# Optimization experiments

Measured on AMD Instinct MI355X. Metric: run time of the kernel, lower is better.

Reference implementation:

```python
import jax, jax.numpy as jnp
from jax import lax
import numpy as np

D_MODEL = 2048
BATCH = 4
SEQ = 4096
DEPTH = 1

MLSTM_HEADS = 4
MLSTM_DK = 256
MLSTM_DV = 256
MLSTM_CONV = 4
MLSTM_CHUNK = 64
RWKV_HEADS = 16
RWKV_HEAD = 64
RWKV_WIDTH = RWKV_HEADS * RWKV_HEAD
W_LORA = 96
A_LORA = 96
G_LORA = 256
PEER_HEADS = 8
N_KEYS = 128
N_EXPERTS = N_KEYS * N_KEYS
PEER_TOPK = 16
D_KEY = 256
EXPERT_BLOCK = 128
RMS_EPS = 1e-6
GN_EPS = 64e-5
L2_EPS = 1e-12

MLSTM_QK = MLSTM_HEADS * MLSTM_DK
MLSTM_V = MLSTM_HEADS * MLSTM_DV
MLSTM_COLS = 2 * MLSTM_QK + 2 * MLSTM_V + 2 * MLSTM_HEADS
RWKV_COLS = 3 * RWKV_WIDTH + W_LORA + A_LORA + G_LORA
GATE_COLS = 2 * D_MODEL
D_IN = MLSTM_COLS + RWKV_COLS + GATE_COLS


def rms_norm(x, gain):
    xf = x.astype(jnp.float32)
    y = xf * lax.rsqrt(jnp.mean(xf * xf, axis=-1, keepdims=True) + RMS_EPS)
    return (y * gain.astype(jnp.float32)).astype(x.dtype)


def split_columns(p, sizes):
    offsets = np.cumsum(np.array(sizes))[:-1].tolist()
    return jnp.split(p, offsets, axis=-1)


def token_shift(p):
    return jnp.pad(p, ((0, 0), (1, 0), (0, 0)))[:, :-1]


def causal_depthwise_conv(p, w):
    K, C = w.shape
    return lax.conv_general_dilated(
        p, w[:, None, :].astype(p.dtype), window_strides=(1,), padding=[(K - 1, 0)],
        dimension_numbers=('NWC', 'WIO', 'NWC'), feature_group_count=C)


def mlstm_chunkwise(q, k, v, ig, lf):
    B, H, T, DK = q.shape
    DV = v.shape[-1]
    L = MLSTM_CHUNK
    NC = T // L
    q = q * DK ** -0.5
    causal = jnp.tril(jnp.ones((L, L), dtype=bool))

    def chunks(t):
        return jnp.moveaxis(t.reshape(B, H, NC, L, *t.shape[3:]), 2, 0)

    def step(carry, xs):
        C, n, m = carry
        qc, kc, vc, igc, lfc = xs
        b = jnp.cumsum(lfc, axis=-1)
        dmat = b[..., :, None] - b[..., None, :] + igc[..., None, :]
        dmat = jnp.where(causal, dmat, -jnp.inf)
        inter = b + m[..., None]
        m_t = jnp.maximum(inter, jnp.max(dmat, axis=-1))
        s = jnp.einsum('bhtd,bhsd->bhts', qc, kc) * jnp.exp(dmat - m_t[..., None])
        w_inter = jnp.exp(inter - m_t)
        num = (jnp.einsum('bhts,bhsv->bhtv', s, vc)
               + w_inter[..., None] * jnp.einsum('bhtd,bhdv->bhtv', qc, C))
        den = jnp.sum(s, axis=-1) + w_inter * jnp.einsum('bhtd,bhd->bht', qc, n)
        h = num / jnp.maximum(jnp.abs(den), jnp.exp(-m_t))[..., None]
        g_end = b[..., -1:] - b + igc
        m_new = jnp.maximum(b[..., -1] + m, jnp.max(g_end, axis=-1))
        decay = jnp.exp(b[..., -1] + m - m_new)
        ws = jnp.exp(g_end - m_new[..., None])
        C_new = decay[..., None, None] * C + jnp.einsum('bhsd,bhsv->bhdv', kc * ws[..., None], vc)
        n_new = decay[..., None] * n + jnp.einsum('bhsd,bhs->bhd', kc, ws)
        return (C_new, n_new, m_new), h

    init = (jnp.zeros((B, H, DK, DV), jnp.float32),
            jnp.zeros((B, H, DK), jnp.float32),
            jnp.zeros((B, H), jnp.float32))
    _, h = lax.scan(step, init, tuple(chunks(t) for t in (q, k, v, ig, lf)))
    return jnp.moveaxis(h, 0, 2).reshape(B, H, T, DV)


def mlstm_branch(p, conv_w, b_i, b_f):
    B, T, _ = p.shape
    qk, v, o, i_pre, f_pre = split_columns(p, (2 * MLSTM_QK, MLSTM_V, MLSTM_V, MLSTM_HEADS, MLSTM_HEADS))
    qk = jax.nn.silu(causal_depthwise_conv(qk, conv_w))
    q, k = jnp.split(qk, 2, axis=-1)

    def heads(t):
        return t.reshape(B, T, MLSTM_HEADS, -1).transpose(0, 2, 1, 3).astype(jnp.float32)

    ig = (i_pre + b_i).astype(jnp.float32).transpose(0, 2, 1)
    lf = jax.nn.log_sigmoid((f_pre + b_f).astype(jnp.float32)).transpose(0, 2, 1)
    h = mlstm_chunkwise(heads(q), heads(k), heads(v), ig, lf)
    h = h.transpose(0, 2, 1, 3).reshape(B, T, MLSTM_V).astype(p.dtype)
    return jax.nn.sigmoid(o) * h


def wkv7_scan(r, decay, k, v, aa, bb):
    B, T, H, N = r.shape
    xs = tuple(jnp.moveaxis(t, 1, 0) for t in (r, decay, k, v, aa, bb))

    def step(S, inp):
        r_t, w_t, k_t, v_t, a_t, b_t = inp
        sa = jnp.einsum('bhvk,bhk->bhv', S, a_t)
        S = (S * w_t[:, :, None, :] + sa[..., None] * b_t[:, :, None, :]
             + v_t[..., None] * k_t[:, :, None, :])
        return S, jnp.einsum('bhvk,bhk->bhv', S, r_t)

    _, y = lax.scan(step, jnp.zeros((B, H, N, N), jnp.float32), xs)
    return jnp.moveaxis(y, 0, 1)


def rwkv7_branch(p, mu, w0, w2, a0, a2, g2, k_k, k_a, r_k, ln_w, ln_b):
    B, T, _ = p.shape
    p = p + (token_shift(p) - p) * mu
    r, k, v, wl, al, gl = split_columns(p, (RWKV_WIDTH, RWKV_WIDTH, RWKV_WIDTH, W_LORA, A_LORA, G_LORA))
    w = -jax.nn.softplus(-(w0 + jnp.tanh(wl) @ w2).astype(jnp.float32)) - 0.5
    decay = jnp.exp(-jnp.exp(w))
    a = jax.nn.sigmoid((a0 + al @ a2).astype(jnp.float32))
    g = jax.nn.sigmoid(gl) @ g2

    def heads(t):
        return t.astype(jnp.float32).reshape(B, T, RWKV_HEADS, RWKV_HEAD)

    kk = heads(k * k_k)
    kk = kk / jnp.maximum(jnp.sqrt(jnp.sum(kk * kk, axis=-1, keepdims=True)), L2_EPS)
    k = k.astype(jnp.float32) * (1.0 + (a - 1.0) * k_a)
    rh, kh, vh = heads(r), heads(k), heads(v)
    y = wkv7_scan(rh, heads(decay), kh, vh, -kk, kk * heads(a))
    mean = jnp.mean(y, axis=-1, keepdims=True)
    var = jnp.mean(jnp.square(y - mean), axis=-1, keepdims=True)
    y = ((y - mean) * lax.rsqrt(var + GN_EPS)).reshape(B, T, RWKV_WIDTH)
    y = y * ln_w.astype(jnp.float32) + ln_b.astype(jnp.float32)
    bonus = jnp.sum(rh * kh * r_k.astype(jnp.float32), axis=-1, keepdims=True) * vh
    y = y + bonus.reshape(B, T, RWKV_WIDTH)
    return y.astype(p.dtype) * g


def peer_ffn(xn, w_query, sub_keys, expert_u, expert_v):
    B, T, D = xn.shape
    NT = B * T
    xt = xn.reshape(NT, D)
    q = (xt @ w_query).reshape(NT, PEER_HEADS, 2, D_KEY // 2).astype(jnp.float32)
    s = jnp.einsum('nhpd,pkd->nhpk', q, sub_keys.astype(jnp.float32))
    v1, i1 = lax.top_k(s[:, :, 0], PEER_TOPK)
    v2, i2 = lax.top_k(s[:, :, 1], PEER_TOPK)
    cand = (v1[..., :, None] + v2[..., None, :]).reshape(NT, PEER_HEADS, PEER_TOPK * PEER_TOPK)
    best, ci = lax.top_k(cand, PEER_TOPK)
    e1 = jnp.take_along_axis(i1, ci // PEER_TOPK, axis=-1)
    e2 = jnp.take_along_axis(i2, ci % PEER_TOPK, axis=-1)
    idx = e1 * N_KEYS + e2
    gate = jax.nn.softmax(best, axis=-1)
    NB = NT // EXPERT_BLOCK
    HK = PEER_HEADS * PEER_TOPK
    xb = xt.reshape(NB, EXPERT_BLOCK, D)
    ib = idx.reshape(NB, EXPERT_BLOCK, HK)
    gb = gate.reshape(NB, EXPERT_BLOCK, HK)

    def block(args):
        xc, ic, gc = args
        act = jax.nn.gelu(jnp.einsum('cd,ced->ce', xc, expert_u[ic]), approximate=False)
        return jnp.einsum('ce,ced->cd', (gc * act).astype(xc.dtype), expert_v[ic])

    return lax.map(block, (xb, ib, gb)).reshape(B, T, D)


def setup_inputs(seed: int = 0) -> dict:
    key = jax.random.key(seed)
    ks = jax.random.split(key, 32)
    L = DEPTH

    def nrm(k, shape, scale):
        return jax.random.normal(k, shape, jnp.float32) * scale

    return {
        "x": nrm(ks[0], (BATCH, SEQ, D_MODEL), 1.0),
        "norm_mix_gain": 1.0 + nrm(ks[1], (L, D_MODEL), 0.05),
        "w_in": nrm(ks[2], (L, D_MODEL, D_IN), D_MODEL ** -0.5),
        "mlstm_conv": nrm(ks[3], (L, MLSTM_CONV, 2 * MLSTM_QK), MLSTM_CONV ** -0.5),
        "mlstm_b_i": nrm(ks[4], (L, MLSTM_HEADS), 0.1),
        "mlstm_b_f": jnp.linspace(3.0, 6.0, MLSTM_HEADS, dtype=jnp.float32)[None] + nrm(ks[5], (L, MLSTM_HEADS), 0.1),
        "rwkv_mu": jax.random.uniform(ks[6], (L, RWKV_COLS), jnp.float32),
        "rwkv_w0": nrm(ks[7], (L, RWKV_WIDTH), 0.5),
        "rwkv_w2": nrm(ks[8], (L, W_LORA, RWKV_WIDTH), W_LORA ** -0.5),
        "rwkv_a0": nrm(ks[9], (L, RWKV_WIDTH), 0.1),
        "rwkv_a2": nrm(ks[10], (L, A_LORA, RWKV_WIDTH), A_LORA ** -0.5),
        "rwkv_g2": nrm(ks[11], (L, G_LORA, RWKV_WIDTH), G_LORA ** -0.5),
        "rwkv_k_k": 0.85 + nrm(ks[12], (L, RWKV_WIDTH), 0.1),
        "rwkv_k_a": 1.0 + nrm(ks[13], (L, RWKV_WIDTH), 0.1),
        "rwkv_r_k": nrm(ks[14], (L, RWKV_HEADS, RWKV_HEAD), 0.1),
        "rwkv_ln_w": 1.0 + nrm(ks[15], (L, RWKV_WIDTH), 0.05),
        "rwkv_ln_b": nrm(ks[16], (L, RWKV_WIDTH), 0.01),
        "proj_mlstm": nrm(ks[17], (L, MLSTM_V, D_MODEL), MLSTM_V ** -0.5),
        "proj_rwkv": nrm(ks[18], (L, RWKV_WIDTH, D_MODEL), RWKV_WIDTH ** -0.5),
        "w_out": nrm(ks[19], (L, D_MODEL, D_MODEL), D_MODEL ** -0.5),
        "norm_ffn_gain": 1.0 + nrm(ks[20], (L, D_MODEL), 0.05),
        "peer_w_query": nrm(ks[21], (L, D_MODEL, PEER_HEADS * D_KEY), D_MODEL ** -0.5),
        "peer_sub_keys": nrm(ks[22], (L, 2, N_KEYS, D_KEY // 2), (D_KEY // 2) ** -0.5),
        "peer_u": nrm(ks[23], (L, N_EXPERTS, D_MODEL), D_MODEL ** -0.5),
        "peer_v": nrm(ks[24], (L, N_EXPERTS, D_MODEL), 0.5 * PEER_HEADS ** -0.5),
        "norm_final_gain": 1.0 + nrm(ks[25], (D_MODEL,), 0.05),
    }


def reference(x, norm_mix_gain, w_in, mlstm_conv, mlstm_b_i, mlstm_b_f, rwkv_mu, rwkv_w0, rwkv_w2,
              rwkv_a0, rwkv_a2, rwkv_g2, rwkv_k_k, rwkv_k_a, rwkv_r_k, rwkv_ln_w, rwkv_ln_b,
              proj_mlstm, proj_rwkv, w_out, norm_ffn_gain, peer_w_query, peer_sub_keys,
              peer_u, peer_v, norm_final_gain):
    h = x
    for l in range(DEPTH):
        xn = rms_norm(h, norm_mix_gain[l])
        p = xn @ w_in[l]
        p_m, p_r, p_g = split_columns(p, (MLSTM_COLS, RWKV_COLS, GATE_COLS))
        y_m = mlstm_branch(p_m, mlstm_conv[l], mlstm_b_i[l], mlstm_b_f[l])
        y_r = rwkv7_branch(p_r, rwkv_mu[l], rwkv_w0[l], rwkv_w2[l], rwkv_a0[l], rwkv_a2[l],
                           rwkv_g2[l], rwkv_k_k[l], rwkv_k_a[l], rwkv_r_k[l], rwkv_ln_w[l], rwkv_ln_b[l])
        g_m, g_r = jnp.split(jax.nn.sigmoid(p_g), 2, axis=-1)
        mixed = g_m * (y_m @ proj_mlstm[l]) + g_r * (y_r @ proj_rwkv[l])
        h = h + mixed @ w_out[l]
        h = h + peer_ffn(rms_norm(h, norm_ffn_gain[l]), peer_w_query[l], peer_sub_keys[l],
                         peer_u[l], peer_v[l])
    return rms_norm(h, norm_final_gain)
```

## Files before the change

### kernel.hip

```cpp
#include <hip/hip_runtime.h>
#include <hip/hip_cooperative_groups.h>
#include <cstdio>
namespace cg = cooperative_groups;

#define LAS __attribute__((address_space(3)))
typedef unsigned short bf16_t;
typedef short bf16x8 __attribute__((ext_vector_type(8)));
typedef float f32x4 __attribute__((ext_vector_type(4)));
typedef unsigned u32x4 __attribute__((ext_vector_type(4)));
typedef unsigned u32x2 __attribute__((ext_vector_type(2)));

constexpr int NT = 16384, SEQ = 4096, DM = 2048;
constexpr int LDPM = 4096, LDPR = 3584, LDPG = 4096, N1 = 11776;
constexpr size_t MiB = 1024ull * 1024ull;
constexpr size_t OFF_PM = 0, OFF_PR = 128 * MiB, OFF_PG = 240 * MiB, OFF_XN = 368 * MiB, OFF_WINT = 432 * MiB, OFF_WTS = 478 * MiB;
constexpr size_t OFF_PMT = OFF_WTS, OFF_PRT = OFF_WTS + 4 * MiB, OFF_WOT = OFF_WTS + 8 * MiB, OFF_WQT = OFF_WTS + 16 * MiB, OFF_WAT = OFF_WTS + 24 * MiB,
                 OFF_G2T = OFF_WTS + 25 * MiB, OFF_SUBK = OFF_WTS + 25 * MiB + 512 * 1024, WS_NEED = OFF_WTS + 26 * MiB;
constexpr size_t OFF_QC = OFF_XN, OFF_KC = OFF_XN + 32 * MiB, OFF_YR = OFF_WINT, OFF_Q = OFF_XN, OFF_XN2 = OFF_PR, OFF_PU = OFF_PM, OFF_PV = OFF_PM + 2048, OFF_SUBBAR = OFF_SUBK + 192 * 1024, OFF_XBAR = OFF_SUBBAR + 256,
                 OFF_SCU = OFF_SUBK + 64 * 1024, OFF_SCV = OFF_SCU + 64 * 1024;
constexpr size_t DO_WLOG = 0, DO_AG = 32 * MiB, DO_GG = 64 * MiB, DO_ALORA = 96 * MiB, DO_GB = 112 * MiB, DO_GA = DO_GB + 256 * 1024, DO_GW = DO_GA + 256 * 1024;
constexpr int LDS_BYTES = 150528;
#define XCD_BAR_WORDS 3456

struct KP {
// ... 373 lines not shown
#define RW_STEP(O, s) do { \
            f32x2_t pa = S2[0] * lo2(O.a0); f32x2_t py = S2[0] * lo2(O.q0); \
            pa = fma2(S2[1], hi2(O.a0), pa); py = fma2(S2[1], hi2(O.q0), py); pa = fma2(S2[2], lo2(O.a1), pa); py = fma2(S2[2], lo2(O.q1), py); \
            pa = fma2(S2[3], hi2(O.a1), pa); py = fma2(S2[3], hi2(O.q1), py); \
            float sa = pa.x + pa.y, yy = py.x + py.y; \
            sa += dppf<0xB1>(sa); yy += dppf<0xB1>(yy); sa += dppf<0x4E>(sa); yy += dppf<0x4E>(yy); sa += dppf<0x141>(sa); yy += dppf<0x141>(yy); \
            const f32x2_t sa2 = (f32x2_t){sa, sa}, vv2 = (f32x2_t){O.v, O.v}; \
            S2[0] = fma2(S2[0], lo2(O.w0), fma2(vv2, lo2(O.k0), sa2 * lo2(O.b0))); S2[1] = fma2(S2[1], hi2(O.w0), fma2(vv2, hi2(O.k0), sa2 * hi2(O.b0))); \
            S2[2] = fma2(S2[2], lo2(O.w1), fma2(vv2, lo2(O.k1), sa2 * lo2(O.b1))); S2[3] = fma2(S2[3], hi2(O.w1), fma2(vv2, hi2(O.k1), sa2 * hi2(O.b1))); \
            if ((tid0 & 7) == 0) yb[(s) * 32 + rowl] = yy + sa * O.br + O.v * O.kr; } while (0)
            RwOps o0, o1;
            RW_LD(o0, 0);
#pragma unroll 1
            for (int s = 0; s < 32; s += 2) {
                RW_LD(o1, s + 1);
                RW_STEP(o0, s);
                { const int sn = (s + 2 < 32) ? s + 2 : 31; RW_LD(o0, sn); }
                RW_STEP(o1, s + 1);
            }
#undef RW_LD
#undef RW_STEP
            __syncthreads();
        }
    } else {
        const int ht = tid0 - 256, tt = ht >> 3, cg8 = (ht & 7) * 8, ch = h * 64 + cg8;
        float mur[8], muk[8], muv[8], kkc[8], kac[8], rkc[8];
#pragma unroll
        for (int e = 0; e < 8; ++e) { mur[e] = p.mu[ch + e]; muk[e] = p.mu[1024 + ch + e]; muv[e] = p.mu[2048 + ch + e]; kkc[e] = p.k_k[ch + e]; kac[e] = p.k_a[ch + e]; rkc[e] = p.r_k[ch + e]; }
        for (int c = -1; c < 128; ++c) {
            if (c >= 1) {
                const LAS float* yb = (const LAS float*)(lds + ((c - 1) & 1) * BUFB + 49408);
                const int r4 = (ht & 7) * 4; const f32x4 y4 = *(const LAS f32x4*)(yb + tt * 32 + r4);
                u32x2 ov; ov.x = cvt_pk_bf16(y4[0], y4[1]); ov.y = cvt_pk_bf16(y4[2], y4[3]);
                *(u32x2*)(YRAW + (tokbase + (size_t)(c - 1) * 32 + tt) * 1024 + h * 64 + 32 * half + r4) = ov;
            }
            if (c + 1 < 128) {
                const int cn = c + 1, t = cn * 32 + tt; const size_t tok = tokbase + t;
                LAS float* bp = (LAS float*)(lds + (cn & 1) * BUFB);
                const bf16_t* pr_ = PR + tok * LDPR + ch;
                const u32x4 r4 = *(const u32x4*)pr_, k4 = *(const u32x4*)(pr_ + 1024), v4 = *(const u32x4*)(pr_ + 2048);
                u32x4 pr4 = (u32x4){0u, 0u, 0u, 0u}, pk4 = pr4, pv4 = pr4;
                if (t > 0) { pr4 = *(const u32x4*)(pr_ - LDPR); pk4 = *(const u32x4*)(pr_ - LDPR + 1024); pv4 = *(const u32x4*)(pr_ - LDPR + 2048); }
                const u32x4 w4 = *(const u32x4*)(WLOG + tok * 1024 + ch), a4 = *(const u32x4*)(AG + tok * 1024 + ch);
                float r[8], k[8], v[8], kk[8], av[8], dec[8];
                float n2 = 0.f;
#pragma unroll
                for (int e = 0; e < 8; ++e) {
                    const float rc = bfel(r4, e), kc = bfel(k4, e), vc = bfel(v4, e);
                    r[e] = rc + (bfel(pr4, e) - rc) * mur[e]; k[e] = kc + (bfel(pk4, e) - kc) * muk[e]; v[e] = vc + (bfel(pv4, e) - vc) * muv[e];
                    kk[e] = k[e] * kkc[e]; n2 += kk[e] * kk[e]; av[e] = bfel(a4, e); dec[e] = __expf(bfel(w4, e));
                }
                n2 = red8(n2);
                const float inv = 1.f / fmaxf(sqrtf(n2), 1e-12f);
                float br = 0.f, kr = 0.f, bon = 0.f;
                f32x4 oa[2], ob[2], ow[2], ok[2], oq[2], ovv[2];
#pragma unroll
                for (int e = 0; e < 8; ++e) {
                    const float kn = kk[e] * inv, k3 = k[e] * (1.f + (av[e] - 1.f) * kac[e]), bb = kn * av[e];
                    oa[e >> 2][e & 3] = -kn; ob[e >> 2][e & 3] = bb; ow[e >> 2][e & 3] = dec[e]; ok[e >> 2][e & 3] = k3; oq[e >> 2][e & 3] = dec[e] * r[e]; ovv[e >> 2][e & 3] = v[e];
                    br += bb * r[e]; kr += k3 * r[e]; bon += r[e] * k3 * rkc[e];
                }
                br = red8(br); kr = red8(kr); bon = red8(bon);
                LAS float* q_ = bp + tt * 64 + cg8;
#pragma unroll
                for (int i = 0; i < 2; ++i) { *(LAS f32x4*)(q_ + 4 * i) = oa[i]; *(LAS f32x4*)(q_ + 2048 + 4 * i) = ob[i]; *(LAS f32x4*)(q_ + 4096 + 4 * i) = ow[i]; *(LAS f32x4*)(q_ + 6144 + 4 * i) = ok[i];
                    *(LAS f32x4*)(q_ + 8192 + 4 * i) = oq[i]; *(LAS f32x4*)(q_ + 10240 + 4 * i) = ovv[i]; }
                if ((ht & 7) == 0) { bp[12288 + tt] = br; bp[12320 + tt] = kr; if (half == 0) BON[tok * 16 + h] = bon; }
            }
            __syncthreads();
        }
        {
            const LAS float* yb = (const LAS float*)(lds + (127 & 1) * BUFB + 49408);
            const int r4 = (ht & 7) * 4; const f32x4 y4 = *(const LAS f32x4*)(yb + tt * 32 + r4);
            u32x2 ov; ov.x = cvt_pk_bf16(y4[0], y4[1]); ov.y = cvt_pk_bf16(y4[2], y4[3]);
            *(u32x2*)(YRAW + (tokbase + (size_t)127 * 32 + tt) * 1024 + h * 64 + 32 * half + r4) = ov;
        }
    }
}

__device__ void phase_rwkv_post(const KP& p) {
    const bf16_t* PR = (const bf16_t*)(p.ws + OFF_PR);
    const bf16_t* GG = (const bf16_t*)((const unsigned char*)p.out + DO_GG);
    bf16_t* YR = (bf16_t*)(p.ws + OFF_YRAW); const float* BON = (const float*)(p.ws + OFF_BON);
    const int gt = blockIdx.x * 512 + tid_l(), gn = gridDim.x * 512;
    for (int i = gt; i < NT * 256; i += gn) {
        const int tok = i >> 8, h = (i >> 4) & 15, ch = h * 64 + (i & 15) * 4;
        const u32x2 y2 = *(const u32x2*)(YR + (size_t)tok * 1024 + ch), v2 = *(const u32x2*)(PR + (size_t)tok * LDPR + 2048 + ch), g2 = *(const u32x2*)(GG + (size_t)tok * 1024 + ch);
        u32x2 pv2 = (u32x2){0u, 0u};
        if ((tok & (SEQ - 1)) != 0) pv2 = *(const u32x2*)(PR + (size_t)(tok - 1) * LDPR + 2048 + ch);
        const float bon = BON[tok * 16 + h];
        const f32x4 muv = *(const f32x4*)(p.mu + 2048 + ch), lnw = *(const f32x4*)(p.ln_w + ch), lnb = *(const f32x4*)(p.ln_b + ch);
        const f32x4 y = (f32x4){bflo(y2.x), bfhi(y2.x), bflo(y2.y), bfhi(y2.y)}, vc = (f32x4){bflo(v2.x), bfhi(v2.x), bflo(v2.y), bfhi(v2.y)}, vp = (f32x4){bflo(pv2.x), bfhi(pv2.x), bflo(pv2.y), bfhi(pv2.y)};
        const f32x4 g = (f32x4){bflo(g2.x), bfhi(g2.x), bflo(g2.y), bfhi(g2.y)};
        const f32x4 v = vc + (vp - vc) * muv;
        const float mean = red16(y[0] + y[1] + y[2] + y[3]) * (1.f / 64.f);
        const f32x4 d = y - mean;
        const float var = red16(d[0] * d[0] + d[1] * d[1] + d[2] * d[2] + d[3] * d[3]) * (1.f / 64.f);
        const float rs = rsqrtf(var + 64e-5f);
        const f32x4 res = (d * rs * lnw + lnb + bon * v) * g;
        u32x2 ov; ov.x = cvt_pk_bf16(res[0], res[1]); ov.y = cvt_pk_bf16(res[2], res[3]);
        *(u32x2*)(YR + (size_t)tok * 1024 + ch) = ov;
    }
}

typedef short v4i16_t __attribute__((ext_vector_type(4)));
__device__ __forceinline__ bf16x8 tr_frag(const LAS unsigned char* base, int stride_b, int krow0, int ncol0, int lane) {
    const int g = lane >> 4, q = (lane & 15) >> 2, pp = lane & 3;
    const LAS unsigned char* a0 = base + (krow0 + 8 * g + q) * stride_b + (ncol0 + 4 * pp) * 2;
    const v4i16_t x = __builtin_amdgcn_ds_read_tr16_b64_v4i16((LAS v4i16_t*)a0), y = __builtin_amdgcn_ds_read_tr16_b64_v4i16((LAS v4i16_t*)(a0 + 4 * stride_b));
    return (bf16x8){x[0], x[1], x[2], x[3], y[0], y[1], y[2], y[3]};
}
__device__ void mlstm_run(const KP& p, int item, LAS unsigned char* lds) {
    const int tid0 = tid_l();
    const int bh = item >> 3, b = bh >> 2, h = bh & 3, dv0 = (item & 7) * 32;
    const size_t tokbase = (size_t)b * SEQ;
    LAS bf16_t* Qs = (LAS bf16_t*)(lds + 0);
    LAS bf16_t* Ks = (LAS bf16_t*)(lds + 33792);
    LAS bf16_t* Vs = (LAS bf16_t*)(lds + 67584);
    LAS bf16_t* Vws = (LAS bf16_t*)(lds + 74752);
    LAS bf16_t* Ss = (LAS bf16_t*)(lds + 81920);
    LAS bf16_t* CT0 = (LAS bf16_t*)(lds + 91136);
    LAS bf16_t* Os = (LAS bf16_t*)(lds + 141824);
    LAS float* BC = (LAS float*)(lds + 146944);
    LAS float* GAs = (LAS float*)(lds + 147200);
    const bf16_t* QC = (const bf16_t*)(p.ws + OFF_QC); const bf16_t* KC = (const bf16_t*)(p.ws + OFF_KC);
    bf16_t* PM = (bf16_t*)(p.ws + OFF_PM);
    const float* GB = (const float*)((const unsigned char*)p.out + DO_GB); const float* GA = (const float*)((const unsigned char*)p.out + DO_GA); const float* GW = (const float*)((const unsigned char*)p.out + DO_GW);
    for (int i = tid0; i < 2 * 48 * 264 / 2; i += 512) ((LAS unsigned*)CT0)[i] = 0u;
    for (int i = tid0; i < 2 * 64 * 56 / 2; i += 512) ((LAS unsigned*)Vs)[i] = 0u;
    __syncthreads();
    if (tid0 < 64) Vs[tid0 * 56 + 32] = (bf16_t)0x3F80;
    f32x4 cacc[6];
#pragma unroll
    for (int i = 0; i < 6; ++i) cacc[i] = (f32x4){0.f, 0.f, 0.f, 0.f};
    u32x4 q4[4], k4[4], vo4; float gb = 0.f, ga = 0.f, gwv = 0.f;
#define ML_LOAD(c, TID) do { const int row_ = (TID) >> 3, pc_ = (TID) & 7; const size_t tk_ = tokbase + (size_t)(c) * 64; \
        const bf16_t* qp_ = QC + (tk_ + row_) * 1024 + h * 256 + pc_ * 32; const bf16_t* kp_ = KC + (tk_ + row_) * 1024 + h * 256 + pc_ * 32; \
        _Pragma("unroll") for (int i_ = 0; i_ < 4; ++i_) { q4[i_] = *(const u32x4*)(qp_ + 8 * i_); k4[i_] = *(const u32x4*)(kp_ + 8 * i_); } \
        const int sg_ = (TID) & 255, s_ = sg_ >> 2, g_ = sg_ & 3; \
        vo4 = *(const u32x4*)(PM + (tk_ + s_) * LDPM + ((TID) < 256 ? 2048 : 3072) + h * 256 + dv0 + 8 * g_); \
        gwv = GW[bh * SEQ + (c) * 64 + s_]; \
        if ((TID) < 64) { gb = GB[bh * SEQ + (c) * 64 + (TID)]; ga = GA[bh * SEQ + (c) * 64 + (TID)]; } } while (0)
    ML_LOAD(0, tid0);
    __syncthreads();
    int cur = 0;
    for (int c = 0; c < 64; ++c) {
        int tid = tid0; asm volatile("" : "+v"(tid));
        const int lane = tid & 63, w = tid >> 6, fr = lane & 15, fq = lane >> 4;
        LAS bf16_t* CTc = CT0 + cur * (48 * 264); LAS bf16_t* CTn = CT0 + (cur ^ 1) * (48 * 264);
        {
            const int row = tid >> 3, pc = tid & 7;
#pragma unroll
            for (int i = 0; i < 4; ++i) { *(LAS u32x4*)(Qs + row * 264 + pc * 32 + 8 * i) = q4[i]; *(LAS u32x4*)(Ks + row * 264 + pc * 32 + 8 * i) = k4[i]; }
            const int sg = tid & 255, s = sg >> 2, g = sg & 3;
            if (tid < 256) {
                *(LAS u32x4*)(Vs + s * 56 + 8 * g) = vo4;
                u32x4 wv;
#pragma unroll
                for (int e = 0; e < 4; ++e) wv[e] = cvt_pk_bf16(bflo(vo4[e]) * gwv, bfhi(vo4[e]) * gwv);
                *(LAS u32x4*)(Vws + s * 56 + 8 * g) = wv;
                if (g == 0) Vws[s * 56 + 32] = f2bf(gwv);
            } else {
                if (c > 0) { const u32x4 yv = *(const LAS u32x4*)(Os + s * 40 + 8 * g); *(u32x4*)(PM + (tokbase + (size_t)(c - 1) * 64 + s) * LDPM + 3072 + h * 256 + dv0 + 8 * g) = yv; }
                *(LAS u32x4*)(Os + s * 40 + 8 * g) = vo4;
            }
            if (tid < 64) { BC[tid] = gb; GAs[tid] = ga; }
        }
        asm volatile("" ::: "memory");
        if (c + 1 < 64) ML_LOAD(c + 1, tid);
        asm volatile("" ::: "memory");
        __syncthreads();
        {
            const int mt = w >> 1, ntb = (w & 1) * 2;
            f32x4 s0 = (f32x4){0.f, 0.f, 0.f, 0.f}, s1 = s0;
#pragma unroll
            for (int ks = 0; ks < 8; ++ks) {
                const bf16x8 a = *(const LAS bf16x8*)(Qs + (16 * mt + fr) * 264 + 32 * ks + 8 * fq);
                const bf16x8 b0 = *(const LAS bf16x8*)(Ks + (16 * ntb + fr) * 264 + 32 * ks + 8 * fq);
                const bf16x8 b1 = *(const LAS bf16x8*)(Ks + (16 * (ntb + 1) + fr) * 264 + 32 * ks + 8 * fq);
                s0 = __builtin_amdgcn_mfma_f32_16x16x32_bf16(a, b0, s0, 0, 0, 0);
                s1 = __builtin_amdgcn_mfma_f32_16x16x32_bf16(a, b1, s1, 0, 0, 0);
            }
            const int sA = 16 * ntb + fr, sB = sA + 16;
            const float gA = GAs[sA], gB = GAs[sB];
#pragma unroll
            for (int j = 0; j < 4; ++j) {
                const int t = 16 * mt + 4 * fq + j; const float bt = BC[t];
                const float vA = (sA <= t) ? s0[j] * __expf(bt + gA) : 0.f, vB = (sB <= t) ? s1[j] * __expf(bt + gB) : 0.f;
                Ss[t * 72 + sA] = f2bf(vA); Ss[t * 72 + sB] = f2bf(vB);
            }
        }
        __syncthreads();
        {
            const int mt = w >> 1, nt = w & 1;
            f32x4 aA = (f32x4){0.f, 0.f, 0.f, 0.f}, aB = aA, xA = aA, xB = aA;
#pragma unroll
            for (int ks = 0; ks < 2; ++ks) {
                const bf16x8 a = *(const LAS bf16x8*)(Ss + (16 * mt + fr) * 72 + 32 * ks + 8 * fq);
                const bf16x8 bm = tr_frag((const LAS unsigned char*)Vs, 112, 32 * ks, 16 * nt, lane);
                const bf16x8 bx = tr_frag((const LAS unsigned char*)Vs, 112, 32 * ks, 32, lane);
                aA = __builtin_amdgcn_mfma_f32_16x16x32_bf16(a, bm, aA, 0, 0, 0);
                xA = __builtin_amdgcn_mfma_f32_16x16x32_bf16(a, bx, xA, 0, 0, 0);
            }
#pragma unroll
            for (int ks = 0; ks < 8; ++ks) {
                const bf16x8 a = *(const LAS bf16x8*)(Qs + (16 * mt + fr) * 264 + 32 * ks + 8 * fq);
                const bf16x8 bm = *(const LAS bf16x8*)(CTc + (16 * nt + fr) * 264 + 32 * ks + 8 * fq);
                const bf16x8 bx = *(const LAS bf16x8*)(CTc + (32 + fr) * 264 + 32 * ks + 8 * fq);
                aB = __builtin_amdgcn_mfma_f32_16x16x32_bf16(a, bm, aB, 0, 0, 0);
                xB = __builtin_amdgcn_mfma_f32_16x16x32_bf16(a, bx, xB, 0, 0, 0);
            }
#pragma unroll
            for (int j = 0; j < 4; ++j) {
                const int t = 16 * mt + 4 * fq + j; const float eb = __expf(BC[t]);
                const float num = aA[j] + eb * aB[j];
                const float den = __shfl(xA[j] + eb * xB[j], lane & 48);
                const float hv = num / fmaxf(fabsf(den), 1.f);
                LAS bf16_t* op = Os + t * 40 + 16 * nt + fr;
                *op = f2bf(hv * sigm(bf2f(*op)));
            }
            const float decay = __expf(BC[63]);
            bf16x8 bw[3][2];
#pragma unroll
            for (int n3 = 0; n3 < 3; ++n3)
#pragma unroll
                for (int ks = 0; ks < 2; ++ks) bw[n3][ks] = tr_frag((const LAS unsigned char*)Vws, 112, 32 * ks, 16 * n3, lane);
#pragma unroll
            for (int m2 = 0; m2 < 2; ++m2) {
                const int mtk = 2 * w + m2;
                const bf16x8 ka0 = tr_frag((const LAS unsigned char*)Ks, 528, 0, 16 * mtk, lane), ka1 = tr_frag((const LAS unsigned char*)Ks, 528, 32, 16 * mtk, lane);
#pragma unroll
                for (int n3 = 0; n3 < 3; ++n3) {
                    f32x4 cc = cacc[m2 * 3 + n3] * decay;
                    cc = __builtin_amdgcn_mfma_f32_16x16x32_bf16(ka0, bw[n3][0], cc, 0, 0, 0);
                    cc = __builtin_amdgcn_mfma_f32_16x16x32_bf16(ka1, bw[n3][1], cc, 0, 0, 0);
                    cacc[m2 * 3 + n3] = cc;
                    u32x2 pk; pk.x = cvt_pk_bf16(cc[0], cc[1]); pk.y = cvt_pk_bf16(cc[2], cc[3]);
                    *(LAS u32x2*)(CTn + (16 * n3 + fr) * 264 + 16 * mtk + 4 * fq) = pk;
                }
            }
        }
        cur ^= 1;
        __syncthreads();
    }
    if (tid0 >= 256) { const int sg = tid0 & 255, s = sg >> 2, g = sg & 3; const u32x4 yv = *(const LAS u32x4*)(Os + s * 40 + 8 * g);
        *(u32x4*)(PM + (tokbase + (size_t)63 * 64 + s) * LDPM + 3072 + h * 256 + dv0 + 8 * g) = yv; }
#undef ML_LOAD
}

__device__ void phase_norm2(const KP& p) {
    const int tid = tid_l(), lane = tid & 63, G = gridDim.x, bid = blockIdx.x;
    rmsnorm_rows(p.out, p.g_ffn, (bf16_t*)(p.ws + OFF_XN2), bid * 8 + (tid >> 6), G * 8, lane);
}
typedef float v16f_t __attribute__((ext_vector_type(16)));
typedef float v32f_t __attribute__((ext_vector_type(32)));
typedef unsigned v6u_t __attribute__((ext_vector_type(6)));
__device__ void convert_tables(const KP& p, int gw, int nw) {
    const int lane = tid_l() & 63;
    for (int tb = 0; tb < 2; ++tb) {
        const float* src = tb ? p.peer_v : p.peer_u; unsigned char* dst = p.ws + (tb ? OFF_PV : OFF_PU); float* sc = (float*)(p.ws + (tb ? OFF_SCV : OFF_SCU));
        for (int row = gw; row < 16384; row += nw) {
            const float* sp = src + (size_t)row * DM + lane * 32;
            f32x4 v[8]; float am = 0.f;
#pragma unroll
            for (int q = 0; q < 8; ++q) { v[q] = *(const f32x4*)(sp + q * 4);
                am = fmaxf(am, fmaxf(fmaxf(fabsf(v[q][0]), fabsf(v[q][1])), fmaxf(fabsf(v[q][2]), fabsf(v[q][3])))); }
            const unsigned amu = wave_max_u32(__float_as_uint(am));
            const float amax = __uint_as_float(amu);
            float scl = 1.f;
            if (amax > 0.f) scl = exp2f(floorf(log2f(7.5f / amax)));
            if (lane == 0) sc[row] = 1.f / scl;
            v16f_t xa, xb;
#pragma unroll
            for (int q = 0; q < 4; ++q)
#pragma unroll
                for (int j = 0; j < 4; ++j) { xa[q * 4 + j] = v[q][j] * scl; xb[q * 4 + j] = v[4 + q][j] * scl; }
            const v6u_t pk = __builtin_amdgcn_cvt_scalef32_2xpk16_fp6_f32(xa, xb, 1.0f);
            unsigned char* dp = dst + (size_t)row * 8192 + lane * 8;
#pragma unroll
            for (int k = 0; k < 3; ++k) { u32x2 o; o.x = pk[2 * k]; o.y = pk[2 * k + 1]; *(u32x2*)(dp + k * 512) = o; }
        }
    }
}

__device__ void phase_peer(const KP& p, LAS unsigned char* lds) {
    const int tid = tid_l(), lane = tid & 63, w = tid >> 6, fr = lane & 15, fq = lane >> 4;
    LAS unsigned* KEYS = (LAS unsigned*)lds;
    LAS int* TI = (LAS int*)(lds + 32768);
    LAS float* TG = (LAS float*)(lds + 49152);
    const bf16_t* Q = (const bf16_t*)(p.ws + OFF_Q);
    const bf16_t* SK = (const bf16_t*)(p.ws + OFF_SUBK);
    const bf16_t* XN2 = (const bf16_t*)(p.ws + OFF_XN2);
    const unsigned char* PU = p.ws + OFF_PU; const unsigned char* PV = p.ws + OFF_PV;
    const float* SCU = (const float*)(p.ws + OFF_SCU); const float* SCV = (const float*)(p.ws + OFF_SCV);
    float* out = p.out;
    LAS int* IJ = (LAS int*)(lds + 65536);
    int ci[4], cj[4]; bool cv[4];
#pragma unroll
    for (int m = 0; m < 4; ++m) { const int e = m * 16 + fr; int i = 0, base = 0;
        for (; i < 16; ++i) { const int cnt = 16 / (i + 1); if (e < base + cnt) break; base += cnt; }
        cv[m] = i < 16; ci[m] = cv[m] ? i : 0; cj[m] = cv[m] ? e - base : 0;
        if (w == 0 && fq == 0) IJ[e] = cv[m] ? ci[m] * 16 + cj[m] : 0; }
    const int pp_ = w >> 2, ntb = (w & 3) * 2;
    bf16x8 bfr[2][4];
#pragma unroll
    for (int n = 0; n < 2; ++n)
#pragma unroll
        for (int ks = 0; ks < 4; ++ks) bfr[n][ks] = *(const bf16x8*)(SK + (size_t)(pp_ * 128 + 16 * (ntb + n) + fr) * 128 + 32 * ks + 8 * fq);
    __syncthreads();
    LAS float* xs = (LAS float*)(lds + 66048) + w * 2048;
    int soff[32];
    {
        v16f_t ta, tb;
#pragma unroll
        for (int i = 0; i < 16; ++i) { ta[i] = 0.125f * i; tb[i] = (i < 8) ? 2.f + 0.25f * i : 4.f + 0.5f * (i - 8); }
        const v6u_t pk = __builtin_amdgcn_cvt_scalef32_2xpk16_fp6_f32(ta, tb, 1.0f);
        const v32f_t un = __builtin_amdgcn_cvt_scalef32_pk32_f32_fp6(pk, 1.0f);
#pragma unroll
        for (int m = 0; m < 32; ++m) { const float val = un[m]; const float c = val < 2.f ? val * 8.f : (val < 4.f ? 16.f + (val - 2.f) * 4.f : 24.f + (val - 4.f) * 2.f);
            soff[m] = 32 * lane + ((int)(c + 0.5f) & 31); }
    }
    for (int tile = blockIdx.x; tile < NT / 32; tile += gridDim.x) {
        const int tk0 = tile * 32;
        bf16x8 afn[2][4];
#pragma unroll
        for (int mt = 0; mt < 2; ++mt)
#pragma unroll
            for (int ks = 0; ks < 4; ++ks) afn[mt][ks] = *(const bf16x8*)(Q + (size_t)(tk0 + 16 * mt + fr) * DM + pp_ * 128 + 32 * ks + 8 * fq);
        for (int h = 0; h < 8; ++h) {
            {
                bf16x8 af[2][4];
#pragma unroll
                for (int mt = 0; mt < 2; ++mt)
#pragma unroll
                    for (int ks = 0; ks < 4; ++ks) af[mt][ks] = afn[mt][ks];
                if (h + 1 < 8) {
#pragma unroll
                    for (int mt = 0; mt < 2; ++mt)
#pragma unroll
                        for (int ks = 0; ks < 4; ++ks) afn[mt][ks] = *(const bf16x8*)(Q + (size_t)(tk0 + 16 * mt + fr) * DM + (h + 1) * 256 + pp_ * 128 + 32 * ks + 8 * fq);
                }
                f32x4 acc[2][2];
#pragma unroll
                for (int a_ = 0; a_ < 2; ++a_)
#pragma unroll
                    for (int b_ = 0; b_ < 2; ++b_) acc[a_][b_] = (f32x4){0.f, 0.f, 0.f, 0.f};
#pragma unroll
                for (int ks = 0; ks < 4; ++ks)
#pragma unroll
                    for (int mt = 0; mt < 2; ++mt)
#pragma unroll
                        for (int n = 0; n < 2; ++n) acc[mt][n] = __builtin_amdgcn_mfma_f32_16x16x32_bf16(af[mt][ks], bfr[n][ks], acc[mt][n], 0, 0, 0);
#pragma unroll
                for (int mt = 0; mt < 2; ++mt)
#pragma unroll
                    for (int n = 0; n < 2; ++n)
#pragma unroll
                        for (int j = 0; j < 4; ++j) { const int tokl = 16 * mt + 4 * fq + j, key = 16 * (ntb + n) + fr;
                            KEYS[(tokl * 2 + pp_) * 128 + key] = (ordf(acc[mt][n][j]) & ~0x7Fu) | (unsigned)key; }
            }
            __syncthreads();
            {
                const int tokl = 4 * w + fq, rb = lane & 48;
                unsigned top[2];
#pragma unroll
                for (int pp = 0; pp < 2; ++pp) {
                    unsigned kx[8];
#pragma unroll
                    for (int m = 0; m < 8; ++m) kx[m] = KEYS[(tokl * 2 + pp) * 128 + fr + 16 * m];
                    unsigned tp = 0u;
                    for (int it = 0; it < 16; ++it) {
                        unsigned M = max(max(max(kx[0], kx[1]), max(kx[2], kx[3])), max(max(kx[4], kx[5]), max(kx[6], kx[7])));
                        M = max(M, dppu<0xB1>(M)); M = max(M, dppu<0x4E>(M)); M = max(M, dppu<0x141>(M)); M = max(M, dppu<0x140>(M));
                        if (fr == it) tp = M;
#pragma unroll
                        for (int m = 0; m < 8; ++m) kx[m] = (kx[m] == M) ? 0u : kx[m];
                    }
                    top[pp] = tp;
                }
                unsigned cnd[4];
#pragma unroll
                for (int m = 0; m < 4; ++m) {
                    const float v1 = unordf((unsigned)__shfl((int)top[0], rb + ci[m]) & ~0x7Fu), v2 = unordf((unsigned)__shfl((int)top[1], rb + cj[m]) & ~0x7Fu);
                    cnd[m] = cv[m] ? ((ordf(v1 + v2) & ~0x3Fu) | (unsigned)(m * 16 + fr)) : 0u;
                }
                unsigned best = 0u;
                for (int it = 0; it < 16; ++it) {
                    unsigned M = max(max(cnd[0], cnd[1]), max(cnd[2], cnd[3]));
                    M = max(M, dppu<0xB1>(M)); M = max(M, dppu<0x4E>(M)); M = max(M, dppu<0x141>(M)); M = max(M, dppu<0x140>(M));
                    if (fr == it) best = M;
#pragma unroll
                    for (int m = 0; m < 4; ++m) cnd[m] = (cnd[m] == M) ? 0u : cnd[m];
                }
                const int ij = IJ[best & 0x3Fu];
                const float bv = unordf(best & ~0x3Fu);
                const int e1 = __shfl((int)top[0], rb + (ij >> 4)) & 0x7F, e2 = __shfl((int)top[1], rb + (ij & 15)) & 0x7F;
                const float mx = __shfl(bv, rb);
                const float ev = __expf(bv - mx);
                const float sum = red16(ev);
                TI[tokl * 128 + h * 16 + fr] = e1 * 128 + e2; TG[tokl * 128 + h * 16 + fr] = ev / sum;
            }
            __syncthreads();
        }
        for (int q = 0; q < 4; ++q) {
            const int tokl = 4 * w + q; const size_t tok = (size_t)tk0 + tokl;
#pragma unroll
            for (int i = 0; i < 4; ++i) { const u32x4 x4 = *(const u32x4*)(XN2 + tok * DM + i * 512 + lane * 8);
                *(LAS f32x4*)(xs + i * 512 + lane * 8) = (f32x4){bflo(x4[0]), bfhi(x4[0]), bflo(x4[1]), bfhi(x4[1])}; *(LAS f32x4*)(xs + i * 512 + lane * 8 + 4) = (f32x4){bflo(x4[2]), bfhi(x4[2]), bflo(x4[3]), bfhi(x4[3])}; }
            float xv[32], acc[32];
#pragma unroll
            for (int m = 0; m < 32; ++m) { xv[m] = xs[soff[m]]; acc[m] = 0.f; }
#pragma unroll 2
            for (int e = 0; e < 128; ++e) {
                const int idx = __builtin_amdgcn_readfirstlane(TI[tokl * 128 + e]);
                const float gate = __builtin_bit_cast(float, __builtin_amdgcn_readfirstlane(__builtin_bit_cast(int, TG[tokl * 128 + e])));
                const unsigned char* up = PU + (size_t)idx * 8192 + lane * 8; const unsigned char* vp = PV + (size_t)idx * 8192 + lane * 8;
                const u32x2 u0 = *(const u32x2*)up, u1 = *(const u32x2*)(up + 512), u2 = *(const u32x2*)(up + 1024);
                const u32x2 v0 = *(const u32x2*)vp, v1 = *(const u32x2*)(vp + 512), v2 = *(const u32x2*)(vp + 1024);
                const float su = SCU[idx], sv = SCV[idx];
                const v32f_t uf = __builtin_amdgcn_cvt_scalef32_pk32_f32_fp6((v6u_t){u0.x, u0.y, u1.x, u1.y, u2.x, u2.y}, 1.0f);
                float d0 = 0.f, d1 = 0.f, d2 = 0.f, d3 = 0.f;
#pragma unroll
                for (int m = 0; m < 8; ++m) { d0 += xv[4 * m] * uf[4 * m]; d1 += xv[4 * m + 1] * uf[4 * m + 1]; d2 += xv[4 * m + 2] * uf[4 * m + 2]; d3 += xv[4 * m + 3] * uf[4 * m + 3]; }
                const float act = wave_sum((d0 + d1) + (d2 + d3)) * su;
                const float coef = gate * 0.5f * act * (1.f + erff(act * 0.70710678118f)) * sv;
                const v32f_t vf = __builtin_amdgcn_cvt_scalef32_pk32_f32_fp6((v6u_t){v0.x, v0.y, v1.x, v1.y, v2.x, v2.y}, 1.0f);
#pragma unroll
                for (int m = 0; m < 32; ++m) acc[m] += coef * vf[m];
            }
#pragma unroll
            for (int m = 0; m < 32; ++m) xs[soff[m]] = acc[m];
            float ss = 0.f;
            float* orow = out + tok * DM;
            f32x4 hv[8];
#pragma unroll
            for (int i = 0; i < 8; ++i) { const f32x4 pa = *(const LAS f32x4*)(xs + i * 256 + lane * 4); const f32x4 h0 = *(const f32x4*)(orow + i * 256 + lane * 4);
                hv[i] = pa + h0; ss += hv[i][0] * hv[i][0] + hv[i][1] * hv[i][1] + hv[i][2] * hv[i][2] + hv[i][3] * hv[i][3]; }
            ss = wave_sum(ss);
            const float r = rsqrtf(ss * (1.f / DM) + 1e-6f);
#pragma unroll
            for (int i = 0; i < 8; ++i) { const f32x4 g0 = *(const f32x4*)(p.g_final + i * 256 + lane * 4); *(f32x4*)(orow + i * 256 + lane * 4) = hv[i] * r * g0; }
        }
        __syncthreads();
    }
}

#define XB_TMO      128
#define XB_XCNT(j)  (256  + 64 * (j))
#define XB_XSUB(j)  (1280 + 64 * (j))
#define XB_XGEN(j)  (2304 + 64 * (j))
#define XB_TOP      3328
#define XB_TOPGEN   3392
#define XB_SPIN_CAP (1u << 18)
__device__ __forceinline__ unsigned xb_ld(unsigned* p)              { return __hip_atomic_load(p, __ATOMIC_RELAXED, __HIP_MEMORY_SCOPE_AGENT); }
__device__ __forceinline__ unsigned xb_add(unsigned* p, unsigned v) { return __hip_atomic_fetch_add(p, v, __ATOMIC_RELAXED, __HIP_MEMORY_SCOPE_AGENT); }
__device__ __forceinline__ unsigned xb_xcc_id() { return (unsigned)__builtin_amdgcn_s_getreg((3 << 11) | 20) & 0xFu; }
#define XB_SPIN(cond, bar) do { unsigned _sp = 0; while (cond) { __builtin_amdgcn_s_sleep(1); \
    if ((++_sp & 255u) == 0u) { if (xb_ld(&(bar)[XB_TMO])) break; if (_sp > XB_SPIN_CAP) { atomicAdd(&(bar)[XB_TMO], 1u); break; } } } } while (0)
struct XcdBarrier { unsigned* bar; unsigned x; volatile LAS unsigned* st; };
__device__ __forceinline__ XcdBarrier xcd_barrier_post(unsigned* bar, volatile LAS unsigned* st) {
    XcdBarrier b; b.bar = bar; b.x = xb_xcc_id(); b.st = st;
    if (threadIdx.x == 0) (void)xb_add(&bar[XB_XCNT(b.x)], 1u);
    return b;
}
__device__ __forceinline__ void xcd_barrier_complete(unsigned* bar, unsigned x, unsigned& nloc, unsigned& nx) {
    const unsigned G = gridDim.x * gridDim.y * gridDim.z;
    unsigned sum, cnt, mine, sp = 0u;
    for (;;) {
        sum = 0u; cnt = 0u; mine = 0u;
#pragma unroll
        for (unsigned j = 0; j < 16; ++j) { const unsigned c = xb_ld(&bar[XB_XCNT(j)]); sum += c; cnt += (c > 0u) ? 1u : 0u; mine = (j == x) ? c : mine; }
        if (sum == G) break;
        __builtin_amdgcn_s_sleep(1);
        if ((++sp & 255u) == 0u) { if (xb_ld(&bar[XB_TMO])) break; if (sp > XB_SPIN_CAP) { atomicAdd(&bar[XB_TMO], 1u); break; } }
    }
    nloc = mine > 0u ? mine : 1u; nx = cnt > 0u ? cnt : 1u;
}
__device__ __forceinline__ void xcd_barrier(const XcdBarrier& b) {
    asm volatile("s_waitcnt vmcnt(0)" ::: "memory");
    __syncthreads();
    if (threadIdx.x == 0) {
        unsigned* bar = b.bar;
        __builtin_amdgcn_s_waitcnt(0);
        unsigned nloc = b.st[0], nx = b.st[1];
        if (nloc == 0u) { xcd_barrier_complete(bar, b.x, nloc, nx); b.st[0] = nloc; b.st[1] = nx; }
        const unsigned old = xb_add(&bar[XB_XSUB(b.x)], 1u);
        const unsigned gen = old / nloc;
        if (old + 1u == (gen + 1u) * nloc) {
            __builtin_amdgcn_fence(__ATOMIC_RELEASE, "agent");
            asm volatile("s_waitcnt vmcnt(0)" ::: "memory");
            const unsigned og = xb_add(&bar[XB_TOP], 1u);
            const unsigned tg = og / nx;
            if (og + 1u == (tg + 1u) * nx) xb_add(&bar[XB_TOPGEN], 1u);
            else XB_SPIN(xb_ld(&bar[XB_TOPGEN]) == tg, bar);
            __builtin_amdgcn_fence(__ATOMIC_ACQUIRE, "agent");
            xb_add(&bar[XB_XGEN(b.x)], 1u);
            asm volatile("s_waitcnt vmcnt(0)" ::: "memory");
        } else {
            XB_SPIN(xb_ld(&bar[XB_XGEN(b.x)]) == gen, bar);
            __builtin_amdgcn_fence(__ATOMIC_ACQUIRE, "agent");
            asm volatile("s_waitcnt vmcnt(0)" ::: "memory");
        }
    }
    __syncthreads();
}

__global__ void __launch_bounds__(512) fwd_megakernel(KP p) {
    extern __shared__ __attribute__((aligned(16))) unsigned char smem[];
    LAS unsigned char* lds = (LAS unsigned char*)smem;
    cg::grid_group grid = cg::this_grid();
#define GRID_SYNC() do { asm volatile("s_waitcnt vmcnt(0) lgkmcnt(0)" ::: "memory"); __syncthreads(); grid.sync(); asm volatile("" ::: "memory"); } while (0)
    const int G = gridDim.x, bid = blockIdx.x;
    unsigned char* ws = p.ws; unsigned char* dob = (unsigned char*)p.out;

#define RUN_GEMM(MODE, ...) do { unsigned char* ws = lp(p.ws); unsigned char* dob = lp((unsigned char*)p.out); const pg8::Gemm g_ = pg8::Gemm{__VA_ARGS__}; pg8::StaticOrder S_; S_.init(g_.M, g_.N, G, bid); \
        const pg8::Epi<MODE> E_{ws, dob, p.x, p.w0, p.a0}; pg8::gemm_phase(lds, g_, S_, E_); } while (0)
    volatile LAS unsigned* xst = (volatile LAS unsigned*)(lds + 150512);
    if (threadIdx.x < 4) xst[threadIdx.x] = 0u;
    phase_prep(p, lds);
    GRID_SYNC();
    const XcdBarrier xbar = xcd_barrier_post((unsigned*)(p.ws + OFF_XBAR), xst);
#define XSYNC() do { xcd_barrier(xbar); asm volatile("" ::: "memory"); } while (0)
    RUN_GEMM(0, (const bf16_t*)(ws + OFF_XN), (const bf16_t*)(ws + OFF_WINT), NT, N1, 2048, 2048, 2048);
    XSYNC();
    phase_lora_prep(p);
    XSYNC();
    RUN_GEMM(1, (const bf16_t*)(dob + DO_ALORA), (const bf16_t*)(ws + OFF_WAT), NT, 2048, 256, 512, 256);
    RUN_GEMM(2, (const bf16_t*)(dob + DO_ALORA) + 256, (const bf16_t*)(ws + OFF_G2T), NT, 1024, 256, 512, 256);
    XSYNC();
    if (bid < 128) rwkv_scan(p, bid, lds);
    else {
        mlstm_run(p, bid - 128, lds);
        convert_tables(p, (bid - 128) * 8 + (tid_l() >> 6), 1024);
        __builtin_amdgcn_fence(__ATOMIC_RELEASE, "agent"); __syncthreads();
        if (threadIdx.x == 0) { unsigned* cnt = (unsigned*)(p.ws + OFF_SUBBAR); __hip_atomic_fetch_add(cnt, 1u, __ATOMIC_RELAXED, __HIP_MEMORY_SCOPE_AGENT);
            while (__hip_atomic_load(cnt, __ATOMIC_RELAXED, __HIP_MEMORY_SCOPE_AGENT) < 128u) __builtin_amdgcn_s_sleep(2); }
        __syncthreads(); __builtin_amdgcn_fence(__ATOMIC_ACQUIRE, "agent");
        { unsigned char* ws = lp(p.ws); unsigned char* dob = lp((unsigned char*)p.out); const pg8::Gemm g_ = pg8::Gemm{(const bf16_t*)(ws + OFF_PM) + 3072, (const bf16_t*)(ws + OFF_PMT), NT, 2048, 1024, LDPM, 1024};
          pg8::StaticOrder S_; S_.init(g_.M, g_.N, 128, bid - 128); const pg8::Epi<3> E_{ws, dob, p.x, p.w0, p.a0}; pg8::gemm_phase(lds, g_, S_, E_); }
    }
    XSYNC();
    phase_rwkv_post(p);
    XSYNC();
    RUN_GEMM(4, (const bf16_t*)(ws + OFF_YR), (const bf16_t*)(ws + OFF_PRT), NT, 2048, 1024, 1024, 1024);
    XSYNC();
    RUN_GEMM(5, (const bf16_t*)(ws + OFF_PG), (const bf16_t*)(ws + OFF_WOT), NT, 2048, 2048, LDPG, 2048);
    XSYNC();
    phase_norm2(p);
    XSYNC();
    RUN_GEMM(6, (const bf16_t*)(ws + OFF_XN2), (const bf16_t*)(ws + OFF_WQT), NT, 2048, 2048, 2048, 2048);
    XSYNC();
    phase_peer(p, lds);
}

extern "C" void kernel_launch(void* const* d_in, const int* in_sizes, int n_in, void* d_out, int out_size, void* d_ws, size_t ws_size, hipStream_t stream) {
    static int grid_blocks = 0;
    if (grid_blocks == 0) {
        if (n_in != 26 || out_size != NT * DM || ws_size < WS_NEED) { fprintf(stderr, "kernel_launch: unexpected shapes: n_in %d out %d ws %zu (need %zu)\n", n_in, out_size, ws_size, (size_t)WS_NEED); grid_blocks = -1; return; }
        int dev = 0, cus = 0, per_cu = 0;
        hipGetDevice(&dev);
        hipDeviceGetAttribute(&cus, hipDeviceAttributeMultiprocessorCount, dev);
        if (hipFuncSetAttribute((const void*)fwd_megakernel, hipFuncAttributeMaxDynamicSharedMemorySize, LDS_BYTES) != hipSuccess) { fprintf(stderr, "kernel_launch: hipFuncSetAttribute failed\n"); grid_blocks = -1; return; }
        hipOccupancyMaxActiveBlocksPerMultiprocessor(&per_cu, (const void*)fwd_megakernel, 512, LDS_BYTES);
        if (per_cu < 1) { fprintf(stderr, "kernel_launch: occupancy query says %d blocks per CU\n", per_cu); per_cu = 1; }
        (void)hipGetLastError();
        grid_blocks = cus * 1;
    }
    if (grid_blocks < 0) return;
    KP p{};
    const float** pp = (const float**)&p;
    for (int i = 0; i < 26; ++i) pp[i] = (const float*)d_in[i];
    p.out = (float*)d_out; p.ws = (unsigned char*)d_ws;
    void* args[] = {&p};
    hipError_t e = hipLaunchCooperativeKernel((void*)fwd_megakernel, dim3(grid_blocks), dim3(512), args, LDS_BYTES, stream);
    if (e != hipSuccess) fprintf(stderr, "cooperative launch failed: %s (grid %d)\n", hipGetErrorString(e), grid_blocks);
}
```

Before: 3.359 ms.

## Software-pipeline PEER expert weight loads and free registers in retrieval kernel

```diff
diff --git a/kernel.hip b/kernel.hip
--- a/kernel.hip
+++ b/kernel.hip
@@ -699,14 +699,9 @@
         cv[m] = i < 16; ci[m] = cv[m] ? i : 0; cj[m] = cv[m] ? e - base : 0;
         if (w == 0 && fq == 0) IJ[e] = cv[m] ? ci[m] * 16 + cj[m] : 0; }
     const int pp_ = w >> 2, ntb = (w & 3) * 2;
-    bf16x8 bfr[2][4];
-#pragma unroll
-    for (int n = 0; n < 2; ++n)
-#pragma unroll
-        for (int ks = 0; ks < 4; ++ks) bfr[n][ks] = *(const bf16x8*)(SK + (size_t)(pp_ * 128 + 16 * (ntb + n) + fr) * 128 + 32 * ks + 8 * fq);
     __syncthreads();
     LAS float* xs = (LAS float*)(lds + 66048) + w * 2048;
-    int soff[32];
+    LAS int* PERM = (LAS int*)(lds + 65792);
     {
         v16f_t ta, tb;
 #pragma unroll
@@ -715,10 +710,16 @@
         const v32f_t un = __builtin_amdgcn_cvt_scalef32_pk32_f32_fp6(pk, 1.0f);
 #pragma unroll
         for (int m = 0; m < 32; ++m) { const float val = un[m]; const float c = val < 2.f ? val * 8.f : (val < 4.f ? 16.f + (val - 2.f) * 4.f : 24.f + (val - 4.f) * 2.f);
-            soff[m] = 32 * lane + ((int)(c + 0.5f) & 31); }
-    }
+            if (tid == 0) PERM[m] = ((int)(c + 0.5f) & 31); }
+    }
+    __syncthreads();
     for (int tile = blockIdx.x; tile < NT / 32; tile += gridDim.x) {
         const int tk0 = tile * 32;
+        bf16x8 bfr[2][4];
+#pragma unroll
+        for (int n = 0; n < 2; ++n)
+#pragma unroll
+            for (int ks = 0; ks < 4; ++ks) bfr[n][ks] = *(const bf16x8*)(SK + (size_t)(pp_ * 128 + 16 * (ntb + n) + fr) * 128 + 32 * ks + 8 * fq);
         bf16x8 afn[2][4];
 #pragma unroll
         for (int mt = 0; mt < 2; ++mt)
@@ -806,27 +807,35 @@
                 *(LAS f32x4*)(xs + i * 512 + lane * 8) = (f32x4){bflo(x4[0]), bfhi(x4[0]), bflo(x4[1]), bfhi(x4[1])}; *(LAS f32x4*)(xs + i * 512 + lane * 8 + 4) = (f32x4){bflo(x4[2]), bfhi(x4[2]), bflo(x4[3]), bfhi(x4[3])}; }
             float xv[32], acc[32];
 #pragma unroll
-            for (int m = 0; m < 32; ++m) { xv[m] = xs[soff[m]]; acc[m] = 0.f; }
-#pragma unroll 2
-            for (int e = 0; e < 128; ++e) {
-                const int idx = __builtin_amdgcn_readfirstlane(TI[tokl * 128 + e]);
-                const float gate = __builtin_bit_cast(float, __builtin_amdgcn_readfirstlane(__builtin_bit_cast(int, TG[tokl * 128 + e])));
-                const unsigned char* up = PU + (size_t)idx * 8192 + lane * 8; const unsigned char* vp = PV + (size_t)idx * 8192 + lane * 8;
-                const u32x2 u0 = *(const u32x2*)up, u1 = *(const u32x2*)(up + 512), u2 = *(const u32x2*)(up + 1024);
-                const u32x2 v0 = *(const u32x2*)vp, v1 = *(const u32x2*)(vp + 512), v2 = *(const u32x2*)(vp + 1024);
-                const float su = SCU[idx], sv = SCV[idx];
-                const v32f_t uf = __builtin_amdgcn_cvt_scalef32_pk32_f32_fp6((v6u_t){u0.x, u0.y, u1.x, u1.y, u2.x, u2.y}, 1.0f);
-                float d0 = 0.f, d1 = 0.f, d2 = 0.f, d3 = 0.f;
-#pragma unroll
-                for (int m = 0; m < 8; ++m) { d0 += xv[4 * m] * uf[4 * m]; d1 += xv[4 * m + 1] * uf[4 * m + 1]; d2 += xv[4 * m + 2] * uf[4 * m + 2]; d3 += xv[4 * m + 3] * uf[4 * m + 3]; }
-                const float act = wave_sum((d0 + d1) + (d2 + d3)) * su;
-                const float coef = gate * 0.5f * act * (1.f + erff(act * 0.70710678118f)) * sv;
-                const v32f_t vf = __builtin_amdgcn_cvt_scalef32_pk32_f32_fp6((v6u_t){v0.x, v0.y, v1.x, v1.y, v2.x, v2.y}, 1.0f);
-#pragma unroll
-                for (int m = 0; m < 32; ++m) acc[m] += coef * vf[m];
-            }
-#pragma unroll
-            for (int m = 0; m < 32; ++m) xs[soff[m]] = acc[m];
+            for (int m = 0; m < 32; ++m) { xv[m] = xs[32 * lane + PERM[m]]; acc[m] = 0.f; }
+#define PE_ISSUE(E, e_) do { const int ee_ = (e_) < 128 ? (e_) : 127; const int idx_ = __builtin_amdgcn_readfirstlane(TI[tokl * 128 + ee_]); \
+                E.gate = __builtin_bit_cast(float, __builtin_amdgcn_readfirstlane(__builtin_bit_cast(int, TG[tokl * 128 + ee_]))); \
+                const unsigned char* up_ = PU + (size_t)idx_ * 8192 + lane * 8; \
+                E.u0 = *(const u32x2*)up_; E.u1 = *(const u32x2*)(up_ + 512); E.u2 = *(const u32x2*)(up_ + 1024); \
+                E.v0 = *(const u32x2*)(up_ + 2048); E.v1 = *(const u32x2*)(up_ + 2560); E.v2 = *(const u32x2*)(up_ + 3072); \
+                E.su = SCU[idx_]; E.sv = SCV[idx_]; } while (0)
+#define PE_COMPUTE(E) do { \
+                const v32f_t uf = __builtin_amdgcn_cvt_scalef32_pk32_f32_fp6((v6u_t){E.u0.x, E.u0.y, E.u1.x, E.u1.y, E.u2.x, E.u2.y}, 1.0f); \
+                float d0 = 0.f, d1 = 0.f, d2 = 0.f, d3 = 0.f; \
+                _Pragma("unroll") for (int m = 0; m < 8; ++m) { d0 += xv[4 * m] * uf[4 * m]; d1 += xv[4 * m + 1] * uf[4 * m + 1]; d2 += xv[4 * m + 2] * uf[4 * m + 2]; d3 += xv[4 * m + 3] * uf[4 * m + 3]; } \
+                const float act = wave_sum((d0 + d1) + (d2 + d3)) * E.su; \
+                const float coef = E.gate * 0.5f * act * (1.f + erff(act * 0.70710678118f)) * E.sv; \
+                const v32f_t vf = __builtin_amdgcn_cvt_scalef32_pk32_f32_fp6((v6u_t){E.v0.x, E.v0.y, E.v1.x, E.v1.y, E.v2.x, E.v2.y}, 1.0f); \
+                _Pragma("unroll") for (int m = 0; m < 32; ++m) acc[m] += coef * vf[m]; } while (0)
+            {
+                struct PeEx { u32x2 u0, u1, u2, v0, v1, v2; float su, sv, gate; };
+                PeEx q0, q1;
+                PE_ISSUE(q0, 0); PE_ISSUE(q1, 1);
+#pragma unroll 1
+                for (int e = 0; e < 128; e += 2) {
+                    PE_COMPUTE(q0); PE_ISSUE(q0, e + 2);
+                    PE_COMPUTE(q1); PE_ISSUE(q1, e + 3);
+                }
+            }
+#undef PE_ISSUE
+#undef PE_COMPUTE
+#pragma unroll
+            for (int m = 0; m < 32; ++m) xs[32 * lane + PERM[m]] = acc[m];
             float ss = 0.f;
             float* orow = out + tok * DM;
             f32x4 hv[8];
```

Measured after the change: 3.277 ms. 1.03x faster.
